# Performance work log

Measured on AMD Instinct MI355X. Metric: run time of the kernel, lower is better.

The kernel has to match this reference:

```python
import math
import jax, jax.numpy as jnp
from jax import lax

D_MODEL = 1024
BATCH = 16
SEQ = 256
DEPTH = 4
DEC_BATCH = 2
DEC_SEQ = 1024

GRID_W = 64
EPS = 1e-6
D_FF = 2816
N_MOD = 9
N_EVEN = (DEPTH + 1) // 2
N_ODD = DEPTH // 2
POOL_SIZES = (2, 4, 8, 16)
POOL_GROUPS = 4
POOL_CH = 64
A_W = POOL_GROUPS * POOL_CH
DN_HEADS = 6
DN_DK = 128
DN_DV = 128
DN_CONV = 3
DN_CHUNK = 64
QK_W = DN_HEADS * DN_DK
B_W = DN_HEADS * DN_DV
CONV_CH = 2 * QK_W + B_W
P_EVEN = A_W + CONV_CH + B_W + 4 * DN_HEADS
O_EVEN = A_W + B_W
SGU_CHUNK = 128
SGU_HEADS = 6
SGU_CH = 128
C_W = SGU_HEADS * SGU_CH
FN_GROUPS = 4
FN_CH = 64
F_W = FN_GROUPS * FN_CH
P_ODD = 2 * C_W + F_W
O_ODD = C_W + F_W


F32 = jnp.float32


def _rms_norm(x, w):
    xf = x.astype(F32)
    y = xf * lax.rsqrt(jnp.mean(xf * xf, axis=-1, keepdims=True) + EPS)
    return (y * w.astype(F32)).astype(x.dtype)


def _modulate(h, shift, scale):
    return h * (1 + scale) + shift


def _swiglu(h, w_gate, w_up, w_down):
    return (jax.nn.silu(h @ w_gate) * (h @ w_up)) @ w_down


def _l2norm(x):
    return x * lax.rsqrt(jnp.sum(x * x, axis=-1, keepdims=True) + EPS)


def _grid_pos_embed(n_tok, dtype):
    rows = n_tok // GRID_W
    r = jnp.broadcast_to(jnp.arange(rows, dtype=F32)[:, None], (rows, GRID_W)).reshape(-1)
    col = jnp.broadcast_to(jnp.arange(GRID_W, dtype=F32)[None, :], (rows, GRID_W)).reshape(-1)
    quarter = D_MODEL // 4
    freq = jnp.exp(-math.log(10000.0) * jnp.arange(quarter, dtype=F32) / quarter)

    def emb(p):
        ang = p[:, None] * freq[None, :]
        return jnp.concatenate([jnp.sin(ang), jnp.cos(ang)], axis=-1)

    return jnp.concatenate([emb(r), emb(col)], axis=-1).astype(dtype)


def _pool_mixer(p, w, scale):
    bn, n, _ = p.shape
    pf = p.astype(F32).reshape(bn, n, POOL_GROUPS, POOL_CH)
    csum = jnp.concatenate([jnp.zeros_like(pf[:, :1]), jnp.cumsum(pf, axis=1)], axis=1)
    t = jnp.arange(n)
    outs = []
    for gi, size in enumerate(POOL_SIZES):
        lo = jnp.clip(t - size // 2, 0, n)
        hi = jnp.clip(t + size // 2, 0, n)
        cnt = (hi - lo).astype(F32)[None, :, None]
        cg = csum[:, :, gi]
        outs.append((cg[:, hi] - cg[:, lo]) / cnt - pf[:, :, gi])
    d = jnp.stack(outs, axis=2)
    y = jnp.einsum('blgc,gce->blge', d, w.astype(F32)).reshape(bn, n, A_W)
    return (y * scale.astype(F32)).astype(p.dtype)


def _short_conv(x, w):
    n = x.shape[1]
    pad = DN_CONV // 2
    xp = jnp.pad(x, ((0, 0), (pad, pad), (0, 0)))
    y = xp[:, 0:n] * w[0]
    for tap in range(1, DN_CONV):
        y = y + xp[:, tap:tap + n] * w[tap]
    return y


def _gated_delta_chunked(q, k, v, g, beta, s0):
    bn, n, nh, dk = q.shape
    dv = v.shape[-1]
    nc = n // DN_CHUNK
    cs = DN_CHUNK

    def chunks(t):
        t = t.reshape((bn, nc, cs, nh) + t.shape[3:])
        return jnp.moveaxis(t, 3, 1)

    q, k, v, g, beta = (chunks(t) for t in (q, k, v, g, beta))
    q = q * (dk ** -0.5)
    gc = jnp.cumsum(g, axis=-1)
    idx = jnp.arange(cs)
    lower = idx[:, None] >= idx[None, :]
    strict = idx[:, None] > idx[None, :]
    decay = jnp.exp(jnp.where(lower, gc[..., :, None] - gc[..., None, :], -jnp.inf))
    kb = k * beta[..., None]
    m = jnp.where(strict, jnp.einsum('bhnik,bhnjk->bhnij', kb, k) * decay, 0.0)
    eye = jnp.eye(cs, dtype=F32)
    tinv = lax.linalg.triangular_solve(eye + m, jnp.broadcast_to(eye, m.shape),
                                       left_side=True, lower=True)
    u = tinv @ (v * beta[..., None])
    w = tinv @ (kb * jnp.exp(gc)[..., None])
    a_intra = jnp.einsum('bhnik,bhnjk->bhnij', q, k) * decay
    q_dec = q * jnp.exp(gc)[..., None]
    k_dec = k * jnp.exp(gc[..., -1:] - gc)[..., None]
    g_last = jnp.exp(gc[..., -1])

    def step(s, inp):
        q_i, k_i, u_i, w_i, a_i, gl_i = inp
        v_new = u_i - w_i @ s
        o = q_i @ s + a_i @ v_new
        s = s * gl_i[..., None, None] + jnp.einsum('bhck,bhcv->bhkv', k_i, v_new)
        return s, o

    xs = tuple(jnp.moveaxis(t, 2, 0) for t in (q_dec, k_dec, u, w, a_intra, g_last))
    s_final, o = lax.scan(step, s0, xs)
    o = jnp.moveaxis(jnp.moveaxis(o, 0, 2), 1, 3).reshape(bn, n, nh, dv)
    return o, s_final


def _deltanet_mixer(qkv, z, b_f, b_b, a_f, a_b, conv_w, a_log, dt_bias, norm_w, s0):
    bn, n, _ = qkv.shape
    hq = jax.nn.silu(_short_conv(qkv.astype(F32), conv_w.astype(F32)))
    q, k, v = jnp.split(hq, [QK_W, 2 * QK_W], axis=-1)
    q = _l2norm(q.reshape(bn, n, DN_HEADS, DN_DK))
    k = _l2norm(k.reshape(bn, n, DN_HEADS, DN_DK))
    v = v.reshape(bn, n, DN_HEADS, DN_DV)
    a_log = a_log.astype(F32)
    dt_bias = dt_bias.astype(F32)
    s0 = s0.astype(F32)
    g_f = -jnp.exp(a_log[0]) * jax.nn.softplus(a_f.astype(F32) + dt_bias[0])
    g_b = -jnp.exp(a_log[1]) * jax.nn.softplus(a_b.astype(F32) + dt_bias[1])
    beta_f = jax.nn.sigmoid(b_f.astype(F32))
    beta_b = jax.nn.sigmoid(b_b.astype(F32))
    o_f, s_f = _gated_delta_chunked(q, k, v, g_f, beta_f, s0[:, 0])
    rev = lambda t: jnp.flip(t, axis=1)
    o_b, s_b = _gated_delta_chunked(rev(q), rev(k), rev(v), rev(g_b), rev(beta_b), s0[:, 1])
    o = o_f + rev(o_b)
    o = o * lax.rsqrt(jnp.mean(o * o, axis=-1, keepdims=True) + EPS) * norm_w.astype(F32)
    o = o * jax.nn.silu(z.astype(F32).reshape(bn, n, DN_HEADS, DN_DV))
    return o.reshape(bn, n, B_W).astype(qkv.dtype), jnp.stack([s_f, s_b], axis=1)


def _sgu_mixer(uv, norm_w, w_s, b_s):
    bn, n, _ = uv.shape
    u, v = jnp.split(jax.nn.gelu(uv), 2, axis=-1)
    vf = v.astype(F32)
    mu = jnp.mean(vf, axis=-1, keepdims=True)
    var = jnp.mean(jnp.square(vf - mu), axis=-1, keepdims=True)
    vn = (vf - mu) * lax.rsqrt(var + EPS) * norm_w.astype(F32)
    vn = vn.reshape(bn, n // SGU_CHUNK, SGU_CHUNK, SGU_HEADS, SGU_CH)
    mixed = jnp.einsum('hps,bnshc->bnphc', w_s.astype(F32), vn) + b_s.astype(F32).T[:, :, None]
    return u * mixed.reshape(bn, n, C_W).astype(u.dtype)


def _fourier_mixer(f, w):
    bn, n, _ = f.shape
    ff = f.astype(F32).reshape(bn, n, FN_GROUPS, FN_CH)
    spec = jnp.fft.fft2(ff, axes=(1, 3), norm='ortho').real
    y = jnp.einsum('blgc,gce->blge', spec, w.astype(F32)).reshape(bn, n, F_W)
    return y.astype(f.dtype)


def _trunk(x, cond, init_state, ffn1_norm, ffn1_w_gate, ffn1_w_up, ffn1_w_down, mix_norm,
           ffn2_norm, ffn2_w_gate, ffn2_w_up, ffn2_w_down, ada_w, ada_b, ev_w_in, ev_w_out,
           pool_w, pool_scale, dn_conv_w, dn_a_log, dn_dt_bias, dn_norm_w, od_w_in, od_w_out,
           sgu_norm, sgu_w, sgu_b, fnet_w, final_norm):
    ev_splits = [A_W, A_W + CONV_CH, A_W + CONV_CH + B_W, A_W + CONV_CH + B_W + DN_HEADS,
                 A_W + CONV_CH + B_W + 2 * DN_HEADS, A_W + CONV_CH + B_W + 3 * DN_HEADS]
    final_states = []
    for l in range(DEPTH):
        mod = (jax.nn.silu(cond) @ ada_w[l] + ada_b[l])[:, None, :]
        sh1, sc1, g1, sh2, sc2, g2, sh3, sc3, g3 = jnp.split(mod, N_MOD, axis=-1)
        h = _modulate(_rms_norm(x, ffn1_norm[l]), sh1, sc1)
        x = x + 0.5 * g1 * _swiglu(h, ffn1_w_gate[l], ffn1_w_up[l], ffn1_w_down[l])
        h = _modulate(_rms_norm(x, mix_norm[l]), sh2, sc2)
        if l % 2 == 0:
            e = l // 2
            p_a, qkv, z, b_f, b_b, a_f, a_b = jnp.split(h @ ev_w_in[e], ev_splits, axis=-1)
            y_a = _pool_mixer(p_a, pool_w[e], pool_scale[e])
            y_b, s_fin = _deltanet_mixer(qkv, z, b_f, b_b, a_f, a_b, dn_conv_w[e], dn_a_log[e],
                                         dn_dt_bias[e], dn_norm_w[e], init_state[:, e])
            final_states.append(s_fin)
            mix = jnp.concatenate([y_a, y_b], axis=-1) @ ev_w_out[e]
        else:
            j = l // 2
            uv, f = jnp.split(h @ od_w_in[j], [2 * C_W], axis=-1)
            y_c = _sgu_mixer(uv, sgu_norm[j], sgu_w[j], sgu_b[j])
            y_d = _fourier_mixer(f, fnet_w[j])
            mix = jnp.concatenate([y_c, y_d], axis=-1) @ od_w_out[j]
        x = x + g2 * mix
        h = _modulate(_rms_norm(x, ffn2_norm[l]), sh3, sc3)
        x = x + 0.5 * g3 * _swiglu(h, ffn2_w_gate[l], ffn2_w_up[l], ffn2_w_down[l])
    return _rms_norm(x, final_norm), jnp.stack(final_states, axis=1)


def setup_inputs(seed: int = 0) -> dict:
    key = jax.random.key(seed)
    ks = iter(jax.random.split(key, 40))

    def nrm(shape, scale):
        return jax.random.normal(next(ks), shape, F32) * scale

    def gain(shape):
        return 1.0 + 0.02 * jax.random.normal(next(ks), shape, F32)

    d = D_MODEL
    a_log = jnp.log(jax.random.uniform(next(ks), (N_EVEN, 2, DN_HEADS), F32, 1.0, 16.0))
    dt = jnp.exp(jax.random.uniform(next(ks), (N_EVEN, 2, DN_HEADS), F32)
                 * (math.log(0.1) - math.log(0.001)) + math.log(0.001))
    dt_bias = dt + jnp.log(-jnp.expm1(-dt))
    return {
        'x_prompt': nrm((BATCH, SEQ, d), 1.0),
        'x_sample': nrm((DEC_BATCH, DEC_SEQ, d), 1.0),
        'state_delta': nrm((DEC_BATCH, N_EVEN, 2, DN_HEADS, DN_DK, DN_DV), DN_DK ** -0.5),
        'c': nrm((DEC_BATCH, d), 1.0),
        'c_ctx': nrm((d,), 1.0),
        'ffn1_norm': gain((DEPTH, d)),
        'ffn1_w_gate': nrm((DEPTH, d, D_FF), d ** -0.5),
        'ffn1_w_up': nrm((DEPTH, d, D_FF), d ** -0.5),
        'ffn1_w_down': nrm((DEPTH, D_FF, d), D_FF ** -0.5),
        'mix_norm': gain((DEPTH, d)),
        'ffn2_norm': gain((DEPTH, d)),
        'ffn2_w_gate': nrm((DEPTH, d, D_FF), d ** -0.5),
        'ffn2_w_up': nrm((DEPTH, d, D_FF), d ** -0.5),
        'ffn2_w_down': nrm((DEPTH, D_FF, d), D_FF ** -0.5),
        'ada_w': nrm((DEPTH, d, N_MOD * d), 0.5 * d ** -0.5),
        'ada_b': nrm((DEPTH, N_MOD * d), 0.02),
        'ev_w_in': nrm((N_EVEN, d, P_EVEN), d ** -0.5),
        'ev_w_out': nrm((N_EVEN, O_EVEN, d), O_EVEN ** -0.5),
        'pool_w': nrm((N_EVEN, POOL_GROUPS, POOL_CH, POOL_CH), POOL_CH ** -0.5),
        'pool_scale': gain((N_EVEN, A_W)),
        'dn_conv_w': nrm((N_EVEN, DN_CONV, CONV_CH), DN_CONV ** -0.5),
        'dn_a_log': a_log,
        'dn_dt_bias': dt_bias,
        'dn_norm_w': gain((N_EVEN, DN_DV)),
        'od_w_in': nrm((N_ODD, d, P_ODD), d ** -0.5),
        'od_w_out': nrm((N_ODD, O_ODD, d), O_ODD ** -0.5),
# ... rest of the reference not shown
```

## Files before the change

kernel.hip:

```cpp
#include <hip/hip_runtime.h>
#include <cstdio>
#include <cstdint>

#ifndef ONE_LAUNCH
#define ONE_LAUNCH 1
#endif

#define GAS __attribute__((address_space(1)))
#define LAS __attribute__((address_space(3)))
#define CAS __attribute__((address_space(4)))
typedef unsigned short bf16;
typedef float f32x4 __attribute__((ext_vector_type(4)));
typedef float f32x2 __attribute__((ext_vector_type(2)));
typedef short bf16x8 __attribute__((ext_vector_type(8)));
typedef unsigned u32x4 __attribute__((ext_vector_type(4)));
typedef unsigned u32x2 __attribute__((ext_vector_type(2)));

constexpr int D = 1024, NCTX = 4096, NLAT = 2048, M = 6144, FF = 2816, DEPTH = 4;
constexpr int CTX_B = 16, CTX_L = 256, LAT_B = 2, LAT_L = 1024;
constexpr int NUP = 2 * FF;
constexpr int P_EVEN = 3352, P_EVEN_PAD = 3584, P_ODD = 1792;
constexpr int LDP = 3584;
constexpr int NH = 6, DK = 128;
constexpr float EPS = 1e-6f;
// ... 294 lines not shown
        if (tid < 3 * BN) {
            h.g = mod[((size_t)(layer * 3 + c) * 9 + gidx) * 1024 + col0 + j] * scale;
            h.c = nwn[col0 + j] * (mod[((size_t)(ln * 3 + c) * 9 + wn * 3 + 1) * 1024 + col0 + j] + 1.0f);
        }
    }
    template <int NFRAG> __device__ __forceinline__ void stage(const Hold<NFRAG>& h, LAS float* sc, int tid) const {
        constexpr int BN = 32 * NFRAG;
        if (tid < 3 * BN) { sc[256 + tid] = h.g; sc[256 + 3 * BN + tid] = h.c; }
    }
    template <int NFRAG> __device__ __forceinline__ void operator()(f32x4 (&acc)[3][NFRAG], const Hold<NFRAG>& h, int row, int colq, int fq, const LAS float* sc, int lrow, int lcol) const {
        constexpr int BN = 32 * NFRAG, RBX = 64 * NFRAG, RBS = 32 * NFRAG, PX = RBX + 16, PS = RBS + 16;
        const int wm = lrow / 48, wn = lcol / (16 * NFRAG), fr = lrow - wm * 48, lane = fq * 16 + fr;
        LAS unsigned char* imx = (LAS unsigned char*)sc + 8192 + (wm * 2 + wn) * (48 * PX);
        u32x2 hsw[3][NFRAG];
#pragma unroll
        for (int mf = 0; mf < 3; ++mf) {
            const int rr = row + mf * 16, cnd = cond_of_row(rr);
            const LAS float* gp = sc + 256 + cnd * BN + lcol; const LAS float* cp = sc + 256 + 3 * BN + cnd * BN + lcol;
            float ssq = 0.f;
#pragma unroll
            for (int nf = 0; nf < NFRAG; ++nf) {
                const f32x4 x = h.xv[mf][nf] + acc[mf][nf] * *(const LAS f32x4*)(gp + nf * 16);
                *(LAS f32x4*)(imx + (mf * 16 + fr) * PX + nf * 64 + fq * 16) = x;
                if (ssn) {
                    const f32x4 hs = x * *(const LAS f32x4*)(cp + nf * 16);
                    hsw[mf][nf].x = pk2(hs[0], hs[1]); hsw[mf][nf].y = pk2(hs[2], hs[3]);
                    ssq += (x[0] * x[0] + x[1] * x[1]) + (x[2] * x[2] + x[3] * x[3]);
                }
            }
            if (ssn) { ssq += __shfl_xor(ssq, 16); ssq += __shfl_xor(ssq, 32); if (fq == 0) atomicAdd(ssn + rr, ssq); }
        }
        const size_t o0 = (size_t)(row - fr) * D + (colq - fq * 4);
        image_store<RBX, PX>(imx, (unsigned char*)(X + o0), (size_t)D * 4, lane);
        if (ssn) {
#pragma unroll
            for (int mf = 0; mf < 3; ++mf)
#pragma unroll
                for (int nf = 0; nf < NFRAG; ++nf) *(LAS u32x2*)(imx + (mf * 16 + fr) * PS + nf * 32 + fq * 8) = hsw[mf][nf];
            image_store<RBS, PS>(imx, (unsigned char*)(XS + o0), (size_t)D * 2, lane);
        }
    }
};
struct EpiStore {
    bf16* P; float* GT; Pre pre;
    template <int NFRAG> struct Hold { PreHold ph; };
    template <int NFRAG> __device__ __forceinline__ void preload(Hold<NFRAG>& h, int, int, int tid, int row0, int col0) const { pre_fetch(pre, h.ph, tid, row0, col0, 32 * NFRAG); }
    template <int NFRAG> __device__ __forceinline__ void stage(const Hold<NFRAG>& h, LAS float* sc, int tid) const { pre_write(h.ph, sc, tid, 32 * NFRAG); }
    template <int NFRAG> __device__ __forceinline__ void operator()(f32x4 (&acc)[3][NFRAG], const Hold<NFRAG>&, int row, int colq, int fq, const LAS float* sc, int lrow, int lcol) const {
        constexpr int RB = 32 * NFRAG, PB = RB + 16;
        const int wm = lrow / 48, wn = lcol / (16 * NFRAG), fr = lrow - wm * 48, lane = fq * 16 + fr;
        LAS unsigned char* img = (LAS unsigned char*)sc + 8192 + (wm * 2 + wn) * (48 * PB);
#pragma unroll
        for (int mf = 0; mf < 3; ++mf) {
            const int rr = row + mf * 16; const float rs = sc[lrow + mf * 16];
            const LAS float* bp = sc + 256 + cond_of_row(rr) * (32 * NFRAG) + lcol;
#pragma unroll
            for (int nf = 0; nf < NFRAG; ++nf) {
                const f32x4 v = acc[mf][nf] * rs + *(const LAS f32x4*)(bp + nf * 16);
                const int c = colq + nf * 16;
                u32x2 w; w.x = pk2(v[0], v[1]); w.y = pk2(v[2], v[3]);
                *(LAS u32x2*)(img + (mf * 16 + fr) * PB + nf * 32 + fq * 8) = w;
                if (c >= 3328 && c < 3352) *(f32x4*)(GT + (size_t)rr * 24 + (c - 3328)) = v;
            }
        }
        image_store<RB, PB>(img, (unsigned char*)(P + (size_t)(row - fr) * LDP + (colq - fq * 4)), (size_t)LDP * 2, lane);
    }
};

template <int NFRAG, class Epi>
__device__ __forceinline__ void gemm_phase(Frame& F, const bf16* A, const bf16* Bt, int K, int N, const Epi& E) {
    constexpr int BN = 32 * NFRAG;
    const int NT = N / BN, nitems = 32 * NT;
    for (int i = F.vcu; i < nitems; i += F.G) {
        const int panel = (i >> 3) & 31, ct = (i & 7) + 8 * (i >> 8);
        gemm_tile<NFRAG, Epi>(F.lds, F.tid, A, Bt, K, panel * 192, ct * BN, E);
    }
}

__device__ __forceinline__ void transpose_item(const float* W, int K, int N, int ldw, bf16* WT, int mode, LAS float* scr, int item, int lane, const float* shp, float* biasp) {
    const int nblk = (N + 63) / 64, kb = item / nblk, nb = item % nblk, k0 = 64 * kb, n0 = 64 * nb;
    const int lc = (lane & 15) * 4, lr = lane >> 4;
    f32x4 v[16];
#pragma unroll
    for (int i = 0; i < 16; ++i) v[i] = (n0 + lc < N) ? *(const f32x4*)(W + (size_t)(k0 + 4 * i + lr) * ldw + n0 + lc) : (f32x4){0.f, 0.f, 0.f, 0.f};
    float sh0 = 0.f, sh1 = 0.f, sh2 = 0.f;
    if (biasp) { sh0 = shp[k0 + lane]; sh1 = shp[9216 + k0 + lane]; sh2 = shp[2 * 9216 + k0 + lane]; }
#pragma unroll
    for (int i = 0; i < 16; ++i) { LAS float* p = scr + (4 * i + lr) * 65 + lc; p[0] = v[i][0]; p[1] = v[i][1]; p[2] = v[i][2]; p[3] = v[i][3]; }
    asm volatile("s_waitcnt lgkmcnt(0)" ::: "memory");
    const int c = lane & 7;
#pragma unroll
    for (int j = 0; j < 8; ++j) {
        const int nl = (lane >> 3) + 8 * j, n = n0 + nl; const LAS float* s = scr + (8 * c) * 65 + nl;
        u32x4 o; o.x = pk2(s[0 * 65], s[1 * 65]); o.y = pk2(s[2 * 65], s[3 * 65]); o.z = pk2(s[4 * 65], s[5 * 65]); o.w = pk2(s[6 * 65], s[7 * 65]);
        const int dr = (mode == 0) ? n : ((n >> 1) * 4 + (n & 1) + (mode == 2 ? 2 : 0));
        if (n < N) *(u32x4*)(WT + (size_t)dr * K + k0 + 8 * c) = o;
    }
    if (biasp) {
        float b0 = 0.f, b1 = 0.f, b2 = 0.f;
#pragma unroll
        for (int kk = 0; kk < 64; ++kk) {
            const float w = scr[kk * 65 + lane];
            b0 += w * __builtin_bit_cast(float, __builtin_amdgcn_readlane(__builtin_bit_cast(int, sh0), kk));
            b1 += w * __builtin_bit_cast(float, __builtin_amdgcn_readlane(__builtin_bit_cast(int, sh1), kk));
            b2 += w * __builtin_bit_cast(float, __builtin_amdgcn_readlane(__builtin_bit_cast(int, sh2), kk));
        }
        const int n = n0 + lane, dr = (mode == 0) ? n : ((n >> 1) * 4 + (n & 1) + (mode == 2 ? 2 : 0));
        if (n < N) { atomicAdd(biasp + dr, b0); atomicAdd(biasp + NBMAX + dr, b1); atomicAdd(biasp + 2 * NBMAX + dr, b2); }
    }
    asm volatile("s_waitcnt lgkmcnt(0)" ::: "memory");
}

__device__ __forceinline__ void phase_setup(Frame& F) {
    const CAS Args& a = *F.a;
    unsigned char* ws = a.ws;
    {
        LAS float* sc = (LAS float*)F.lds;
        LAS float* red = sc + 3 * 1024;
        for (int i = F.tid; i < 3 * 1024; i += 512) { const int c = i >> 10, k = i & 1023; const float v = (c == 0) ? a.in[I_CCTX][k] : a.in[I_C][(c - 1) * 1024 + k]; sc[i] = silu_f(v); }
        __syncthreads();
        float* mod = (float*)(ws + WS_MOD);
        for (int it = F.vcu; it < 4 * 288; it += F.G) {
            const int l = it / 288, r_ = it % 288, kr = r_ / 36, seg = r_ % 36;
            const int k0 = kr * 128 + F.wave * 16;
            const float* W = a.in[I_ADAW] + (size_t)l * 1024 * 9216 + (size_t)k0 * 9216 + seg * 256 + F.lane * 4;
            f32x4 w[16];
#pragma unroll
            for (int k = 0; k < 16; ++k) w[k] = *(const f32x4*)(W + (size_t)k * 9216);
            f32x4 s0 = {0, 0, 0, 0}, s1 = s0, s2 = s0;
#pragma unroll
            for (int k = 0; k < 16; ++k) { s0 += w[k] * sc[k0 + k]; s1 += w[k] * sc[1024 + k0 + k]; s2 += w[k] * sc[2048 + k0 + k]; }
            LAS float* rp = red + (F.wave * 64 + F.lane) * 12;
#pragma unroll
            for (int j = 0; j < 4; ++j) { rp[j] = s0[j]; rp[4 + j] = s1[j]; rp[8 + j] = s2[j]; }
            __syncthreads();
            if (F.tid < 256) {
                const int ln = F.tid >> 2, j = F.tid & 3, n = seg * 256 + F.tid;
#pragma unroll
                for (int c = 0; c < 3; ++c) {
                    float s = 0.f;
#pragma unroll
                    for (int wv = 0; wv < 8; ++wv) s += red[(wv * 64 + ln) * 12 + c * 4 + j];
                    if (kr == 0) s += a.in[I_ADAB][l * 9216 + n];
                    atomicAdd(mod + (size_t)(l * 3 + c) * 9216 + n, s);
                }
            }
            __syncthreads();
        }
        __syncthreads();
    }
    {
        const int gw = F.vcu * 8 + F.wave, NGW = F.G * 8;
        for (int it = gw; it < 2 * NH * 16384 / 512; it += NGW) {
            const float* sp = a.in[I_SGUW] + (size_t)it * 512 + F.lane * 8;
            const f32x4 x0 = *(const f32x4*)sp, x1 = *(const f32x4*)(sp + 4);
            u32x4 o; o.x = pk2(x0[0], x0[1]); o.y = pk2(x0[2], x0[3]); o.z = pk2(x1[0], x1[1]); o.w = pk2(x1[2], x1[3]);
            *(u32x4*)((bf16*)(ws + WS_SGUW) + (size_t)it * 512 + F.lane * 8) = o;
        }
        __syncthreads();
    }
    {
        const int gw = F.vcu * 8 + F.wave, NGW = F.G * 8;
        for (int it = gw; it < 2 * (P_EVEN_PAD - P_EVEN); it += NGW) {
            const int e = it / (P_EVEN_PAD - P_EVEN), rr = P_EVEN + it % (P_EVEN_PAD - P_EVEN);
            u32x4* p = (u32x4*)((bf16*)(ws + WS_EVIN + (size_t)e * EVIN_SZ) + (size_t)rr * D);
            p[F.lane] = (u32x4){0, 0, 0, 0}; p[64 + F.lane] = (u32x4){0, 0, 0, 0};
        }
        float* X = (float*)(ws + WS_X);
        for (int row = gw; row < M; row += NGW) {
            float* xo = X + (size_t)row * D;
            if (row < NCTX) {
                const f32x4* src = (const f32x4*)(a.in[I_XP] + (size_t)row * D);
#pragma unroll
                for (int j = 0; j < 4; ++j) ((f32x4*)xo)[j * 64 + F.lane] = src[j * 64 + F.lane];
            } else {
                const int t = (row - NCTX) & (LAT_L - 1); const float pr = (float)(t >> 6), pc = (float)(t & 63);
                const float* src = a.in[I_XS] + (size_t)(row - NCTX) * D;
#pragma unroll
                for (int j = 0; j < 16; ++j) {
                    const int ch = j * 64 + F.lane, seg = ch >> 8, i = ch & 255;
                    const float freq = expf(-9.210340371976184f * (float)i * (1.0f / 256.0f));
                    const float ang = ((seg < 2) ? pr : pc) * freq;
                    const float pe = (seg & 1) ? cosf(ang) : sinf(ang);
                    xo[ch] = src[ch] + pe;
                }
            }
        }
    }
}

__device__ __forceinline__ const bf16* sub_weight(unsigned char* ws, int s, int& N) {
    const int l = s / 3, which = s % 3, e = l >> 1;
    if (which != 1) { N = NUP; return (const bf16*)(ws + WS_WUP + (size_t)(l * 2 + (which == 2 ? 1 : 0)) * WUP_SZ); }
    if ((l & 1) == 0) { N = P_EVEN_PAD; return (const bf16*)(ws + WS_EVIN + (size_t)e * EVIN_SZ); }
    N = 2048; return (const bf16*)(ws + WS_ODIN + (size_t)e * ODIN_SZ);
}
__device__ __forceinline__ void phase_init(Frame& F) {
    const CAS Args& a = *F.a; unsigned char* ws = a.ws;
    const float* mod = (const float*)(ws + WS_MOD);
    const int gw = F.vcu * 8 + F.wave, NGW = F.G * 8;
    {
        LAS float* T = (LAS float*)F.lds;
        LAS float* wt = T + 64 * 128;
        LAS float* tw = wt + 64 * 65;
        if (F.tid < 64) { tw[F.tid] = cospif((float)F.tid * (1.f / 32.f)); tw[64 + F.tid] = sinpif((float)F.tid * (1.f / 32.f)); }
        __syncthreads();
        for (int it = F.vcu; it < 2 * 4 * 16; it += F.G) {
            const int j = it >> 6, g = (it >> 4) & 3, k0 = (it & 15) * 64;
            const float* Wg = a.in[I_FNETW] + ((size_t)j * 4 + g) * 4096;
            {
                const int c = F.tid >> 3, eb = (F.tid & 7) * 8;
// ... 410 lines not shown
#pragma unroll
            for (int mf = 0; mf < 4; ++mf) uc[mf] = un[mf];
            if (c + 1 < nch) {
                const int rn = rec + 2 * NH;
                DN_STAGE((c + 1) & 1, rn);
#pragma unroll
                for (int mf = 0; mf < 4; ++mf) un[mf] = *(const u32x2*)(gU + (size_t)rn * 8192 + dvc * 64 + mf * 16 + 4 * fq);
                gln = gGL[rn];
            }
            if (active) {
            bf16x8 Sb[4];
#pragma unroll
            for (int ks = 0; ks < 4; ++ks) {
                u32x4 t; t.x = pk2(S[2 * ks][0], S[2 * ks][1]); t.y = pk2(S[2 * ks][2], S[2 * ks][3]); t.z = pk2(S[2 * ks + 1][0], S[2 * ks + 1][1]); t.w = pk2(S[2 * ks + 1][2], S[2 * ks + 1][3]);
                Sb[ks] = __builtin_bit_cast(bf16x8, t);
            }
#pragma unroll
            for (int mf = 0; mf < 8; ++mf) S[mf] = S[mf] * gl;
            f32x4 vn[4], o[4];
#pragma unroll
            for (int mf = 0; mf < 4; ++mf) {
                vn[mf][0] = __builtin_bit_cast(float, uc[mf].x << 16); vn[mf][1] = __builtin_bit_cast(float, uc[mf].x & 0xffff0000u);
                vn[mf][2] = __builtin_bit_cast(float, uc[mf].y << 16); vn[mf][3] = __builtin_bit_cast(float, uc[mf].y & 0xffff0000u);
                o[mf] = (f32x4){0.f, 0.f, 0.f, 0.f};
            }
            const unsigned sbb = (unsigned)(uintptr_t)L + (unsigned)(c & 1) * BUF;
            const unsigned aWQ = sbb + fr * 256, aAK = sbb + fr * 128;
            unsigned xw[4], xa[2];
#pragma unroll
            for (int ks = 0; ks < 4; ++ks) xw[ks] = (unsigned)(((ks * 4 + fq) ^ fr) << 4);
#pragma unroll
            for (int ks = 0; ks < 2; ++ks) xa[ks] = (unsigned)(((ks * 4 + fq) ^ ((fr >> 1) & 7)) << 4);
#define DN_FADDR(f) (((f) < 32) ? (aWQ + ((((f) & 7) < 4) ? oW : oQ) + ((f) >> 3) * 4096 + xw[(f) & 3]) : (((f) < 40) ? (aAK + oA + (((f) - 32) >> 1) * 2048 + xa[((f) - 32) & 1]) : (aAK + oK + (((f) - 40) >> 1) * 2048 + xa[((f) - 40) & 1])))
            bf16x8 ring[8], Vb[2];
#pragma unroll
            for (int f = 0; f < 7; ++f) { DS_READ128(ring[f], DN_FADDR(f)); }
#pragma unroll
            for (int f = 0; f < 56; ++f) {
                if (f + 7 < 56) { DS_READ128(ring[(f + 7) & 7], DN_FADDR(f + 7)); }
                lgkm_wait((f + 7 < 56) ? 7 : (55 - f));
                asm volatile("" : "+v"(ring[f & 7]));
                __builtin_amdgcn_sched_barrier(0);
                if (f == 32) {
#pragma unroll
                    for (int ks = 0; ks < 2; ++ks) {
                        u32x4 t; t.x = pk2(vn[2 * ks][0], vn[2 * ks][1]); t.y = pk2(vn[2 * ks][2], vn[2 * ks][3]); t.z = pk2(vn[2 * ks + 1][0], vn[2 * ks + 1][1]); t.w = pk2(vn[2 * ks + 1][2], vn[2 * ks + 1][3]);
                        Vb[ks] = __builtin_bit_cast(bf16x8, t);
                    }
                }
                if (f < 32) { const int mf = f >> 3, j = f & 7; if (j < 4) vn[mf] = MFMA16(ring[f & 7], Sb[j], vn[mf]); else o[mf] = MFMA16(ring[f & 7], Sb[j - 4], o[mf]); }
                else if (f < 40) { const int g = f - 32; o[g >> 1] = MFMA16(ring[f & 7], Vb[g & 1], o[g >> 1]); }
                else { const int g = f - 40; S[g >> 1] = MFMA16(ring[f & 7], Vb[g & 1], S[g >> 1]); }
            }
#undef DN_FADDR
#pragma unroll
            for (int mf = 0; mf < 4; ++mf)
#pragma unroll
                for (int r = 0; r < 4; ++r) {
                    const int step = c * 64 + mf * 16 + 4 * fq + r, row = row0 + (dir ? (Ls - 1 - step) : step);
                    O[(size_t)row * 768 + h * 128 + dvc] = o[mf][r];
                }
            }
            rec += 2 * NH;
        }
#undef DN_STAGE
        if (!lat) {
            float* so = a.out + (size_t)M * D + ((((size_t)seq * 2 + e) * 2 + dir) * NH + h) * 128 * 128;
#pragma unroll
            for (int mf = 0; mf < 8; ++mf)
#pragma unroll
                for (int r = 0; r < 4; ++r) so[(size_t)(mf * 16 + 4 * fq + r) * 128 + dvc] = S[mf][r];
        }
    }
    __syncthreads();
}

__device__ __forceinline__ void phase_dn_fin(Frame& F, int e) {
    const CAS Args& a = *F.a;
    const bf16* P = (const bf16*)(a.ws + WS_P);
    const float* OF = (const float*)(a.ws + WS_OF); const float* OB = (const float*)(a.ws + WS_OB);
    bf16* Y = (bf16*)(a.ws + WS_Y);
    const float* nw = a.in[I_DNNW] + e * 128;
    const int gw = F.vcu * 8 + F.wave, NGW = F.G * 8;
    for (int it = gw; it < M * NH; it += NGW) {
        const int row = it / NH, h = it % NH, c2 = F.lane * 2;
        const size_t o = (size_t)row * 768 + h * 128 + c2;
        const f32x2 v = *(const f32x2*)(OF + o) + *(const f32x2*)(OB + o);
        const float ms = wave_sum(v[0] * v[0] + v[1] * v[1]) * (1.f / 128.f);
        const float rs = rsq_f(ms + EPS);
        const unsigned zr = *(const unsigned*)(P + (size_t)row * LDP + 2560 + h * 128 + c2);
        const f32x2 z = {__builtin_bit_cast(float, zr << 16), __builtin_bit_cast(float, zr & 0xffff0000u)};
        const f32x2 w = *(const f32x2*)(nw + c2);
        *(unsigned*)(Y + (size_t)row * D + 256 + h * 128 + c2) = pk2(v[0] * rs * w[0] * silu_f(z[0]), v[1] * rs * w[1] * silu_f(z[1]));
    }
    const float* pw = a.in[I_POOLW] + (size_t)e * 4 * 64 * 64; const float* ps = a.in[I_POOLS] + e * 256;
    LAS float* xs = (LAS float*)F.lds;
    LAS float* dl = xs + 80 * 64;
    LAS float* wl = dl + 64 * 65;
    for (int it = F.vcu; it < (M / 64) * 4; it += F.G) {
        const int blk = it >> 2, g = it & 3, r0 = blk * 64; int s0, Ls; seq_of_row(r0, s0, Ls);
        __syncthreads();
        for (int i = F.tid; i < 80 * 16; i += 512) {
            const int rr = i >> 4, c4 = (i & 15) * 4, row = r0 - 8 + rr;
            const bool in = (row >= s0) && (row < s0 + Ls);
            const u32x2 pr = in ? *(const u32x2*)(P + (size_t)row * LDP + g * 64 + c4) : (u32x2){0, 0};
            *(LAS f32x4*)(xs + rr * 64 + c4) = (f32x4){__builtin_bit_cast(float, pr.x << 16), __builtin_bit_cast(float, pr.x & 0xffff0000u), __builtin_bit_cast(float, pr.y << 16), __builtin_bit_cast(float, pr.y & 0xffff0000u)};
        }
        for (int i = F.tid; i < 1024; i += 512) *(LAS f32x4*)(wl + i * 4) = *(const f32x4*)(pw + g * 4096 + i * 4);
        __syncthreads();
        {
            const int t = F.tid >> 3, c8 = (F.tid & 7) * 8, row = r0 + t, tl = row - s0, half = 1 << g;
            const int lo = max(tl - half, 0), hi = min(tl + half, Ls);
            float sum[8];
#pragma unroll
            for (int q = 0; q < 8; ++q) sum[q] = 0.f;
            for (int p = lo; p < hi; ++p) {
                const LAS float* xr = xs + (p - tl + t + 8) * 64 + c8;
                const f32x4 a0 = *(const LAS f32x4*)xr, a1 = *(const LAS f32x4*)(xr + 4);
#pragma unroll
                for (int q = 0; q < 4; ++q) { sum[q] += a0[q]; sum[4 + q] += a1[q]; }
            }
            const float inv = 1.0f / (float)(hi - lo);
            const LAS float* xc = xs + (t + 8) * 64 + c8;
#pragma unroll
            for (int q = 0; q < 8; ++q) dl[t * 65 + c8 + q] = sum[q] * inv - xc[q];
        }
        __syncthreads();
        {
            const int t = F.tid >> 3, e8 = (F.tid & 7) * 8;
            float y[8];
#pragma unroll
            for (int q = 0; q < 8; ++q) y[q] = 0.f;
            for (int c = 0; c < 64; ++c) {
                const float d = dl[t * 65 + c];
                const f32x4 w0 = *(const LAS f32x4*)(wl + c * 64 + e8), w1 = *(const LAS f32x4*)(wl + c * 64 + e8 + 4);
#pragma unroll
                for (int q = 0; q < 4; ++q) { y[q] += d * w0[q]; y[4 + q] += d * w1[q]; }
            }
            const f32x4 s0v = *(const f32x4*)(ps + g * 64 + e8), s1v = *(const f32x4*)(ps + g * 64 + e8 + 4);
            u32x4 o; o.x = pk2(y[0] * s0v[0], y[1] * s0v[1]); o.y = pk2(y[2] * s0v[2], y[3] * s0v[3]); o.z = pk2(y[4] * s1v[0], y[5] * s1v[1]); o.w = pk2(y[6] * s1v[2], y[7] * s1v[3]);
            *(u32x4*)(Y + (size_t)(r0 + t) * D + g * 64 + e8) = o;
        }
    }
    __syncthreads();
}

struct EpiOdd {
    bf16* G; float* ZR; float* ZI; float* ST; Pre pre;
    template <int NFRAG> struct Hold { PreHold ph; };
    template <int NFRAG> __device__ __forceinline__ void preload(Hold<NFRAG>& h, int, int, int tid, int row0, int col0) const { pre_fetch(pre, h.ph, tid, row0, col0, 32 * NFRAG); }
    template <int NFRAG> __device__ __forceinline__ void stage(const Hold<NFRAG>& h, LAS float* sc, int tid) const { pre_write(h.ph, sc, tid, 32 * NFRAG); }
    template <int NFRAG> __device__ __forceinline__ void operator()(f32x4 (&acc)[3][NFRAG], const Hold<NFRAG>&, int row, int colq, int fq, const LAS float* sc, int lrow, int lcol) const {
        const int ct = colq >> 8;
        constexpr int RB = 32 * NFRAG, PB = RB + 16;
        const int wm = lrow / 48, wn = lcol / (16 * NFRAG), fr = lrow - wm * 48, lane = fq * 16 + fr;
        LAS unsigned char* img = (LAS unsigned char*)sc + 8192 + (wm * 2 + wn) * (48 * PB);
        if (ct < 6) {
#pragma unroll
            for (int mf = 0; mf < 3; ++mf) {
                const int rr = row + mf * 16; float s1 = 0.f, s2 = 0.f;
                const float rs = sc[lrow + mf * 16]; const LAS float* bp = sc + 256 + cond_of_row(rr) * (32 * NFRAG) + lcol;
#pragma unroll
                for (int nf = 0; nf < NFRAG; ++nf) {
                    const f32x4 v = acc[mf][nf] * rs + *(const LAS f32x4*)(bp + nf * 16);
                    const float g0 = gelu_tanh(v[0]), g1 = gelu_tanh(v[1]), g2 = gelu_tanh(v[2]), g3 = gelu_tanh(v[3]);
                    u32x2 w; w.x = pk2(g0, g1); w.y = pk2(g2, g3);
                    *(LAS u32x2*)(img + (mf * 16 + fr) * PB + nf * 32 + fq * 8) = w;
                    s1 += (g0 + g1) + (g2 + g3); s2 += (g0 * g0 + g1 * g1) + (g2 * g2 + g3 * g3);
                }
                if (ct >= 3) {
                    s1 += __shfl_xor(s1, 16); s1 += __shfl_xor(s1, 32); s2 += __shfl_xor(s2, 16); s2 += __shfl_xor(s2, 32);
                    if (fq == 0) { atomicAdd(ST + (size_t)rr * 2, s1); atomicAdd(ST + (size_t)rr * 2 + 1, s2); }
                }
            }
            image_store<RB, PB>(img, (unsigned char*)(G + (size_t)(row - fr) * 1536 + (colq - fq * 4)), (size_t)1536 * 2, lane);
        } else {
            float* Z = (ct == 6) ? ZR : ZI; const int cb = colq - ct * 256;
#pragma unroll
            for (int mf = 0; mf < 3; ++mf) {
                const int rr = row + mf * 16; const float rs = sc[lrow + mf * 16]; const LAS float* bp = sc + 256 + cond_of_row(rr) * (32 * NFRAG) + lcol;
#pragma unroll
                for (int nf = 0; nf < NFRAG; ++nf) *(f32x4*)(Z + (size_t)rr * 256 + cb + nf * 16) = acc[mf][nf] * rs + *(const LAS f32x4*)(bp + nf * 16);
            }
        }
    }
};

constexpr double c_pi = 3.14159265358979323846;
constexpr double c_sin_poly(double x) { double t = x, s = x; for (int i = 1; i < 14; ++i) { t *= -x * x / ((2 * i) * (2 * i + 1)); s += t; } return s; }
constexpr double c_cos_poly(double x) { double t = 1, s = 1; for (int i = 1; i < 14; ++i) { t *= -x * x / ((2 * i - 1) * (2 * i)); s += t; } return s; }
constexpr int c_bitrev(int x, int n) { int r = 0; for (int b = 1; b < n; b <<= 1) { r = (r << 1) | (x & 1); x >>= 1; } return r; }
template <int N, int HALF, int BASE, int J>
__device__ __forceinline__ void fft_bf(float (&re)[N], float (&im)[N]) {
    constexpr int ia = BASE + J, ib = ia + HALF;
    constexpr float c = (float)c_cos_poly(c_pi * J / HALF), s = (float)c_sin_poly(c_pi * J / HALF);
    const float ar = re[ia], ai = im[ia], br = re[ib], bi = im[ib];
    re[ia] = ar + br; im[ia] = ai + bi;
    const float dr = ar - br, di = ai - bi;
    if constexpr (J == 0) { re[ib] = dr; im[ib] = di; }
    else if constexpr (2 * J == HALF) { re[ib] = di; im[ib] = -dr; }
    else { re[ib] = dr * c + di * s; im[ib] = di * c - dr * s; }
    if constexpr (J + 1 < HALF) fft_bf<N, HALF, BASE, J + 1>(re, im);
    else if constexpr (BASE + 2 * HALF < N) fft_bf<N, HALF, BASE + 2 * HALF, 0>(re, im);
    else if constexpr (HALF > 1) fft_bf<N, HALF / 2, 0, 0>(re, im);
}
template <int R, int P>
__device__ __forceinline__ void fa_store(const float (&zr)[R], const float (&zi)[R], float* BR, float* BI, int row0, int n2, int col, const LAS float* twN) {
    constexpr int k1 = c_bitrev(P, R);
    const int t = k1 * n2; const float c = twN[t], s = twN[R * R + t];
    const size_t o = (size_t)(row0 + k1 * R + n2) * 256 + col;
    BR[o] = c * zr[P] + s * zi[P]; BI[o] = c * zi[P] - s * zr[P];
    if constexpr (P + 1 < R) fa_store<R, P + 1>(zr, zi, BR, BI, row0, n2, col, twN);
// ... 208 lines not shown
```

Before: 1.917 ms.

## Use nontemporal weight loads, batch DeltaNet norm per row, enlarge pooling tiles

Weight loads in the transpose and adaLN setup now use nontemporal hints so streamed fp32 weights do not pollute the cache. The DeltaNet output norm now handles all six heads of a row in one wave and interleaves their shuffle reductions, which cuts per-item index math and gives more loads in flight. The pooling mixer now works on 96-row tiles with a per-row sequence lookup, so fewer tiles are needed and each tile's weight load is amortised over more rows. The LDS footprint grows and 96-row tiles can span sequence boundaries, which is handled by the per-row lookup.

```diff
diff --git a/kernel.hip b/kernel.hip
--- a/kernel.hip
+++ b/kernel.hip
@@ -400,7 +400,7 @@
     const int lc = (lane & 15) * 4, lr = lane >> 4;
     f32x4 v[16];
 #pragma unroll
-    for (int i = 0; i < 16; ++i) v[i] = (n0 + lc < N) ? *(const f32x4*)(W + (size_t)(k0 + 4 * i + lr) * ldw + n0 + lc) : (f32x4){0.f, 0.f, 0.f, 0.f};
+    for (int i = 0; i < 16; ++i) v[i] = (n0 + lc < N) ? __builtin_nontemporal_load((const f32x4*)(W + (size_t)(k0 + 4 * i + lr) * ldw + n0 + lc)) : (f32x4){0.f, 0.f, 0.f, 0.f};
     float sh0 = 0.f, sh1 = 0.f, sh2 = 0.f;
     if (biasp) { sh0 = shp[k0 + lane]; sh1 = shp[9216 + k0 + lane]; sh2 = shp[2 * 9216 + k0 + lane]; }
 #pragma unroll
@@ -444,7 +444,7 @@
             const float* W = a.in[I_ADAW] + (size_t)l * 1024 * 9216 + (size_t)k0 * 9216 + seg * 256 + F.lane * 4;
             f32x4 w[16];
 #pragma unroll
-            for (int k = 0; k < 16; ++k) w[k] = *(const f32x4*)(W + (size_t)k * 9216);
+            for (int k = 0; k < 16; ++k) w[k] = __builtin_nontemporal_load((const f32x4*)(W + (size_t)k * 9216));
             f32x4 s0 = {0, 0, 0, 0}, s1 = s0, s2 = s0;
 #pragma unroll
             for (int k = 0; k < 16; ++k) { s0 += w[k] * sc[k0 + k]; s1 += w[k] * sc[1024 + k0 + k]; s2 += w[k] * sc[2048 + k0 + k]; }
@@ -1021,34 +1021,47 @@
     bf16* Y = (bf16*)(a.ws + WS_Y);
     const float* nw = a.in[I_DNNW] + e * 128;
     const int gw = F.vcu * 8 + F.wave, NGW = F.G * 8;
-    for (int it = gw; it < M * NH; it += NGW) {
-        const int row = it / NH, h = it % NH, c2 = F.lane * 2;
-        const size_t o = (size_t)row * 768 + h * 128 + c2;
-        const f32x2 v = *(const f32x2*)(OF + o) + *(const f32x2*)(OB + o);
-        const float ms = wave_sum(v[0] * v[0] + v[1] * v[1]) * (1.f / 128.f);
-        const float rs = rsq_f(ms + EPS);
-        const unsigned zr = *(const unsigned*)(P + (size_t)row * LDP + 2560 + h * 128 + c2);
-        const f32x2 z = {__builtin_bit_cast(float, zr << 16), __builtin_bit_cast(float, zr & 0xffff0000u)};
+    for (int row = gw; row < M; row += NGW) {
+        const int c2 = F.lane * 2;
+        f32x2 v[NH]; unsigned zr[NH]; float ss[NH];
+#pragma unroll
+        for (int h = 0; h < NH; ++h) {
+            const size_t o = (size_t)row * 768 + h * 128 + c2;
+            v[h] = *(const f32x2*)(OF + o) + *(const f32x2*)(OB + o);
+            zr[h] = *(const unsigned*)(P + (size_t)row * LDP + 2560 + h * 128 + c2);
+            ss[h] = v[h][0] * v[h][0] + v[h][1] * v[h][1];
+        }
+#pragma unroll
+        for (int o = 1; o < 64; o <<= 1) {
+#pragma unroll
+            for (int h = 0; h < NH; ++h) ss[h] += __shfl_xor(ss[h], o);
+        }
         const f32x2 w = *(const f32x2*)(nw + c2);
-        *(unsigned*)(Y + (size_t)row * D + 256 + h * 128 + c2) = pk2(v[0] * rs * w[0] * silu_f(z[0]), v[1] * rs * w[1] * silu_f(z[1]));
+#pragma unroll
+        for (int h = 0; h < NH; ++h) {
+            const float rs = rsq_f(ss[h] * (1.f / 128.f) + EPS);
+            const f32x2 z = {__builtin_bit_cast(float, zr[h] << 16), __builtin_bit_cast(float, zr[h] & 0xffff0000u)};
+            *(unsigned*)(Y + (size_t)row * D + 256 + h * 128 + c2) = pk2(v[h][0] * rs * w[0] * silu_f(z[0]), v[h][1] * rs * w[1] * silu_f(z[1]));
+        }
     }
     const float* pw = a.in[I_POOLW] + (size_t)e * 4 * 64 * 64; const float* ps = a.in[I_POOLS] + e * 256;
     LAS float* xs = (LAS float*)F.lds;
-    LAS float* dl = xs + 80 * 64;
-    LAS float* wl = dl + 64 * 65;
-    for (int it = F.vcu; it < (M / 64) * 4; it += F.G) {
-        const int blk = it >> 2, g = it & 3, r0 = blk * 64; int s0, Ls; seq_of_row(r0, s0, Ls);
-        __syncthreads();
-        for (int i = F.tid; i < 80 * 16; i += 512) {
+    LAS float* dl = xs + 112 * 64;
+    LAS float* wl = dl + 96 * 65;
+    for (int it = F.vcu; it < (M / 96) * 4; it += F.G) {
+        const int blk = it >> 2, g = it & 3, r0 = blk * 96;
+        __syncthreads();
+        for (int i = F.tid; i < 112 * 16; i += 512) {
             const int rr = i >> 4, c4 = (i & 15) * 4, row = r0 - 8 + rr;
-            const bool in = (row >= s0) && (row < s0 + Ls);
+            const bool in = (row >= 0) && (row < M);
             const u32x2 pr = in ? *(const u32x2*)(P + (size_t)row * LDP + g * 64 + c4) : (u32x2){0, 0};
             *(LAS f32x4*)(xs + rr * 64 + c4) = (f32x4){__builtin_bit_cast(float, pr.x << 16), __builtin_bit_cast(float, pr.x & 0xffff0000u), __builtin_bit_cast(float, pr.y << 16), __builtin_bit_cast(float, pr.y & 0xffff0000u)};
         }
         for (int i = F.tid; i < 1024; i += 512) *(LAS f32x4*)(wl + i * 4) = *(const f32x4*)(pw + g * 4096 + i * 4);
         __syncthreads();
-        {
-            const int t = F.tid >> 3, c8 = (F.tid & 7) * 8, row = r0 + t, tl = row - s0, half = 1 << g;
+        for (int u = F.tid; u < 96 * 8; u += 512) {
+            const int t = u >> 3, c8 = (u & 7) * 8, row = r0 + t, half = 1 << g; int s0, Ls; seq_of_row(row, s0, Ls);
+            const int tl = row - s0;
             const int lo = max(tl - half, 0), hi = min(tl + half, Ls);
             float sum[8];
 #pragma unroll
@@ -1059,14 +1072,14 @@
 #pragma unroll
                 for (int q = 0; q < 4; ++q) { sum[q] += a0[q]; sum[4 + q] += a1[q]; }
             }
-            const float inv = 1.0f / (float)(hi - lo);
+            const float inv = rcp_f((float)(hi - lo));
             const LAS float* xc = xs + (t + 8) * 64 + c8;
 #pragma unroll
             for (int q = 0; q < 8; ++q) dl[t * 65 + c8 + q] = sum[q] * inv - xc[q];
         }
         __syncthreads();
-        {
-            const int t = F.tid >> 3, e8 = (F.tid & 7) * 8;
+        for (int u = F.tid; u < 96 * 8; u += 512) {
+            const int t = u >> 3, e8 = (u & 7) * 8;
             float y[8];
 #pragma unroll
             for (int q = 0; q < 8; ++q) y[q] = 0.f;
```

Result: faster. 1.863 ms (-2.8%).
